# Performance work log

Hardware: AMD Instinct MI355X
Metric: run time of the kernel (lower is better)

## Reference

```python
import jax, jax.numpy as jnp
from jax import lax


D_MODEL = 1024
BATCH = 16
SEQ = 2048
DEPTH = 4

N_EVEN = (DEPTH + 1) // 2
N_ODD = DEPTH // 2
HEAD_DIM = 64
EPS = 1e-6

A_WIDTH = D_MODEL // 2
A_EXPAND = 128
A_HEADS = A_WIDTH // A_EXPAND
A_HEAD_V = A_WIDTH // A_HEADS
A_CHUNK = 32

B_WIDTH = D_MODEL - A_WIDTH
B_HEADS = B_WIDTH // HEAD_DIM
DILATED_PATTERNS = ((128, 1), (512, 4), (2048, 16))
B_QBLOCK = 128
EVEN_IN = 4 * A_WIDTH + 3 * B_WIDTH

C_HEADS = D_MODEL // HEAD_DIM
C_KV_HEADS = 4
C_GROUP = C_HEADS // C_KV_HEADS
C_KV_WIDTH = C_KV_HEADS * HEAD_DIM
CMP_LEN = 32
CMP_STRIDE = 16
CMP_HIDDEN = 2 * HEAD_DIM
SLC_BLOCK = 64
SLC_TOPN = 8
SLC_QBLOCK = 32
WIN = 512
WIN_QBLOCK = 128
ODD_IN = D_MODEL + 6 * C_KV_WIDTH + 3 * C_HEADS

D_FF = -(-8 * D_MODEL // (3 * 256)) * 256


def rms_norm(x, g):
    xf = x.astype(jnp.float32)
    y = xf * lax.rsqrt(jnp.mean(xf * xf, axis=-1, keepdims=True) + EPS)
    return (y * g.astype(jnp.float32)).astype(x.dtype)


def alibi_slopes(n):
    return 2.0 ** (-8.0 * jnp.arange(1, n + 1, dtype=jnp.float32) / n)


def hgrn2(q, f_logit, v, gate, lb, o_gain):
    Bn, S, _ = q.shape
    f32 = jnp.float32
    f = lb + (1.0 - lb) * jax.nn.sigmoid(f_logit.astype(f32))
    log_f = jnp.log(f)
    k = 1.0 - f
    q = jax.nn.silu(q.astype(f32))
    v = v.astype(f32)
    n_chunk = S // A_CHUNK

    def chunks(t, d):
        return t.reshape(Bn, n_chunk, A_CHUNK, A_HEADS, d).transpose(1, 0, 3, 2, 4)

    qc, kc, lc = chunks(q, A_EXPAND), chunks(k, A_EXPAND), chunks(log_f, A_EXPAND)
    vc = chunks(v, A_HEAD_V)
    causal = jnp.tril(jnp.ones((A_CHUNK, A_CHUNK), dtype=bool))[:, :, None]

    def step(state, inp):
        qb, kb, vb, lf = inp
        b = jnp.cumsum(lf, axis=-2)
        b_last = b[..., -1:, :]
        diff = b[..., :, None, :] - b[..., None, :, :]
        decay = jnp.exp(jnp.where(causal, diff, -jnp.inf))
        scores = jnp.einsum('bhtk,bhsk,bhtsk->bhts', qb, kb, decay)
        out = (jnp.einsum('bhts,bhsv->bhtv', scores, vb)
               + jnp.einsum('bhtk,bhkv->bhtv', qb * jnp.exp(b), state))
        new_state = (jnp.exp(b_last)[..., 0, :, None] * state
                     + jnp.einsum('bhsk,bhsv->bhkv', kb * jnp.exp(b_last - b), vb))
        return new_state, out

    state0 = jnp.zeros((Bn, A_HEADS, A_EXPAND, A_HEAD_V), f32)
    _, o = lax.scan(step, state0, (qc, kc, vc, lc))
    o = o.transpose(1, 0, 3, 2, 4).reshape(Bn, S, A_HEADS, A_HEAD_V)
    o = o * lax.rsqrt(jnp.mean(o * o, axis=-1, keepdims=True) + EPS)
    return o.reshape(Bn, S, A_WIDTH) * o_gain.astype(f32) * jax.nn.silu(gate.astype(f32))


def dilated_branch(q, k, v, window, dilation, slopes):
    Bn, H, S, dh = q.shape
    L = S // dilation
    w = window // dilation
    qb = min(B_QBLOCK, L)
    nb = L // qb

    def sub(t):
        return t.reshape(Bn, H, L, dilation, dh).transpose(0, 1, 3, 2, 4)

    pad = ((0, 0), (0, 0), (0, 0), (w, 0), (0, 0))
    kp = jnp.pad(sub(k), pad)
    vp = jnp.pad(sub(v), pad)
    kidx = jnp.arange(nb)[:, None] * qb + jnp.arange(qb + w)[None, :]
    k_band = kp[:, :, :, kidx]
    v_band = vp[:, :, :, kidx]
    q_blk = sub(q).reshape(Bn, H, dilation, nb, qb, dh)
    j = jnp.arange(qb)[:, None] - jnp.arange(qb + w)[None, :] + w
    valid = (j >= 0) & (j <= w) & (kidx[:, None, :] >= w)
    s = (jnp.einsum('bhrnqd,bhrnkd->bhrnqk', q_blk, k_band) * dh ** -0.5
         - slopes[:, None, None, None, None] * (j * dilation).astype(jnp.float32))
    s = jnp.where(valid, s, -jnp.inf)
    m = jnp.max(s, axis=-1, keepdims=True)
    e = jnp.exp(s - m)
    l = jnp.sum(e, axis=-1, keepdims=True)
    o = jnp.einsum('bhrnqk,bhrnkd->bhrnqd', e, v_band) / l
    lse = (m + jnp.log(l))[..., 0]
    o = o.reshape(Bn, H, dilation, L, dh).transpose(0, 1, 3, 2, 4).reshape(Bn, H, S, dh)
    lse = lse.reshape(Bn, H, dilation, L).transpose(0, 1, 3, 2).reshape(Bn, H, S)
    return o, lse


def hybrid_mixer(h, w_in, lb, o_gain, q_gain, k_gain, w_out):
    Bn, S, _ = h.shape
    dt = h.dtype
    proj = h @ w_in
    split_at = [A_WIDTH * i for i in range(1, 5)] + [4 * A_WIDTH + B_WIDTH * i for i in range(1, 3)]
    a_q, a_f, a_i, a_g, b_q, b_k, b_v = jnp.split(proj, split_at, axis=-1)
    a_out = hgrn2(a_q, a_f, a_i, a_g, lb, o_gain)

    def heads(t):
        return t.reshape(Bn, S, B_HEADS, HEAD_DIM).transpose(0, 2, 1, 3).astype(jnp.float32)

    q = rms_norm(heads(b_q), q_gain)
    k = rms_norm(heads(b_k), k_gain)
    v = heads(b_v)
    slopes = alibi_slopes(B_HEADS)
    outs, lses = zip(*[dilated_branch(q, k, v, win, dil, slopes) for (win, dil) in DILATED_PATTERNS])
    wts = jax.nn.softmax(jnp.stack(lses), axis=0)
    b_out = jnp.einsum('nbhs,nbhsd->bshd', wts, jnp.stack(outs)).reshape(Bn, S, B_WIDTH)
    mixed = jnp.concatenate([a_out, b_out], axis=-1).astype(dt)
    return mixed @ w_out


def nsa_mixer(h, w_in, q_gain, k_gain, cmp_pe, cmp_w1, cmp_w2, w_out):
    Bn, S, _ = h.shape
    dt = h.dtype
    f32 = jnp.float32
    scale = HEAD_DIM ** -0.5
    proj = h @ w_in
    q, kc, vc, ks, vs, kw, vw, g = jnp.split(
        proj, [D_MODEL + C_KV_WIDTH * i for i in range(7)], axis=-1)
    q = rms_norm(q.reshape(Bn, S, C_KV_HEADS, C_GROUP, HEAD_DIM)
                 .transpose(0, 2, 3, 1, 4).astype(f32), q_gain)

    def kv_heads(t):
        return t.reshape(Bn, S, C_KV_HEADS, HEAD_DIM).transpose(0, 2, 1, 3).astype(f32)

    kc, vc, ks, vs, kw, vw = (kv_heads(t) for t in (kc, vc, ks, vs, kw, vw))
    ks = rms_norm(ks, k_gain[1])
    kw = rms_norm(kw, k_gain[2])
    gates = jax.nn.sigmoid(g.astype(f32)).reshape(Bn, S, 3, C_KV_HEADS, C_GROUP).transpose(2, 0, 3, 4, 1)[..., None]
    slopes = alibi_slopes(C_HEADS).reshape(C_KV_HEADS, C_GROUP)
    pos = jnp.arange(S)

    n_cmp = (S - CMP_LEN) // CMP_STRIDE + 1
    cidx = jnp.arange(n_cmp)[:, None] * CMP_STRIDE + jnp.arange(CMP_LEN)[None, :]

    def compress(t, pe, w1, w2):
        blocks = t[:, :, cidx] + pe.astype(f32)
        blocks = blocks.reshape(Bn, C_KV_HEADS, n_cmp, CMP_LEN * HEAD_DIM)
        return jax.nn.silu(blocks @ w1.astype(f32)) @ w2.astype(f32)

    k_cmp = rms_norm(compress(kc, cmp_pe[0], cmp_w1[0], cmp_w2[0]), k_gain[0])
    v_cmp = compress(vc, cmp_pe[1], cmp_w1[1], cmp_w2[1])
    dist_c = (pos[:, None] - cidx[:, -1][None, :]).astype(f32)
    s_c = (jnp.einsum('bgjtd,bgnd->bgjtn', q, k_cmp) * scale
           - slopes[None, :, :, None, None] * dist_c)
    s_c = jnp.where(dist_c >= 0, s_c, -jnp.inf)
    m_c = jnp.max(s_c, axis=-1, keepdims=True)
    e_c = jnp.exp(s_c - jnp.where(jnp.isfinite(m_c), m_c, 0.0))
    l_c = jnp.sum(e_c, axis=-1, keepdims=True)
    p_c = e_c / jnp.where(l_c > 0, l_c, 1.0)
    o_cmp = jnp.einsum('bgjtn,bgnd->bgjtd', p_c, v_cmp)

    n_slc = S // SLC_BLOCK
    blk = jnp.arange(n_slc)
    c_start = cidx[:, 0]
    overlap = ((c_start[:, None] < (blk[None, :] + 1) * SLC_BLOCK)
               & (c_start[:, None] + CMP_LEN > blk[None, :] * SLC_BLOCK)).astype(f32)
    importance = jnp.einsum('bgjtn,nm->bgtm', p_c, overlap)
    cur = (pos // SLC_BLOCK)[:, None]
    forced = (blk[None, :] == 0) | (blk[None, :] == cur) | (blk[None, :] == cur - 1)
    score = jnp.where(blk[None, :] > cur, -jnp.inf, jnp.where(forced, jnp.inf, importance))
    n_top = min(SLC_TOPN, n_slc)
    top_s, top_i = lax.top_k(score, n_top)
    top_ok = top_s > -jnp.inf
    k_blocks = ks.reshape(Bn, C_KV_HEADS, n_slc, SLC_BLOCK, HEAD_DIM)
    v_blocks = vs.reshape(Bn, C_KV_HEADS, n_slc, SLC_BLOCK, HEAD_DIM)
    gather = jax.vmap(jax.vmap(lambda tb, idx: tb[idx]))
    n_sel_keys = n_top * SLC_BLOCK

    def sel_block(args):
        qb, ib, okb, tb = args
        kg = gather(k_blocks, ib).reshape(Bn, C_KV_HEADS, SLC_QBLOCK, n_sel_keys, HEAD_DIM)
        vg = gather(v_blocks, ib).reshape(Bn, C_KV_HEADS, SLC_QBLOCK, n_sel_keys, HEAD_DIM)
        kpos = (ib[..., None] * SLC_BLOCK + jnp.arange(SLC_BLOCK)).reshape(Bn, C_KV_HEADS, SLC_QBLOCK, n_sel_keys)
        ok = jnp.broadcast_to(okb[..., None], ib.shape + (SLC_BLOCK,)).reshape(Bn, C_KV_HEADS, SLC_QBLOCK, n_sel_keys)
        dist = tb[:, None] - kpos
        valid = (dist >= 0) & ok
        s = (jnp.einsum('bgjqd,bgqmd->bgjqm', qb, kg) * scale
             - slopes[None, :, :, None, None] * dist[:, :, None].astype(f32))
        s = jnp.where(valid[:, :, None], s, -jnp.inf)
        return jnp.einsum('bgjqm,bgqmd->bgjqd', jax.nn.softmax(s, axis=-1), vg)

    n_qb = S // SLC_QBLOCK
    q_r = q.reshape(Bn, C_KV_HEADS, C_GROUP, n_qb, SLC_QBLOCK, HEAD_DIM).transpose(3, 0, 1, 2, 4, 5)
    i_r = top_i.reshape(Bn, C_KV_HEADS, n_qb, SLC_QBLOCK, n_top).transpose(2, 0, 1, 3, 4)
    ok_r = top_ok.reshape(Bn, C_KV_HEADS, n_qb, SLC_QBLOCK, n_top).transpose(2, 0, 1, 3, 4)
    t_r = pos.reshape(n_qb, SLC_QBLOCK)
    o_slc = lax.map(sel_block, (q_r, i_r, ok_r, t_r)).transpose(1, 2, 3, 0, 4, 5).reshape(
        Bn, C_KV_HEADS, C_GROUP, S, HEAD_DIM)

    pad = ((0, 0), (0, 0), (WIN, 0), (0, 0))
    kw_p = jnp.pad(kw, pad)
    vw_p = jnp.pad(vw, pad)
    band = jnp.arange(WIN_QBLOCK + WIN)

    def win_block(args):
        qb, start = args
        kb = lax.dynamic_slice_in_dim(kw_p, start, WIN_QBLOCK + WIN, axis=2)
        vb = lax.dynamic_slice_in_dim(vw_p, start, WIN_QBLOCK + WIN, axis=2)
        qpos = start + jnp.arange(WIN_QBLOCK)
        kpos = start - WIN + band
        dist = qpos[:, None] - kpos[None, :]
        valid = (dist >= 0) & (dist < WIN) & (kpos[None, :] >= 0)
        s = (jnp.einsum('bgjqd,bgkd->bgjqk', qb, kb) * scale
             - slopes[None, :, :, None, None] * dist.astype(f32))
        s = jnp.where(valid, s, -jnp.inf)
        return jnp.einsum('bgjqk,bgkd->bgjqd', jax.nn.softmax(s, axis=-1), vb)

    n_wb = S // WIN_QBLOCK
    q_w = q.reshape(Bn, C_KV_HEADS, C_GROUP, n_wb, WIN_QBLOCK, HEAD_DIM).transpose(3, 0, 1, 2, 4, 5)
    starts = jnp.arange(n_wb) * WIN_QBLOCK
    o_win = lax.map(win_block, (q_w, starts)).transpose(1, 2, 3, 0, 4, 5).reshape(
        Bn, C_KV_HEADS, C_GROUP, S, HEAD_DIM)

# ... rest of the reference not shown
```

## Files before the change

kernel.hip:

```cpp
#include <hip/hip_runtime.h>
#include <hip/hip_cooperative_groups.h>
#include <cstdio>
#include <cstdint>
#include <cstring>
namespace cg = cooperative_groups;

typedef unsigned short u16;
using bf16x8 = __attribute__((ext_vector_type(8))) short;
using f32x16 = __attribute__((ext_vector_type(16))) float;
using u32x4v = __attribute__((ext_vector_type(4))) unsigned;
#define DI __device__ __forceinline__
#define MFMA32(a, b, c) __builtin_amdgcn_mfma_f32_32x32x16_bf16((a), (b), (c), 0, 0, 0)

#ifndef MK_MULTI
#define MK_MULTI 0
#endif

constexpr int T_ = 32768, S_ = 2048;
constexpr float EPSF = 1e-6f;
constexpr float LOG2E = 1.4426950408889634f, LN2 = 0.6931471805599453f;
constexpr int LD_EVEN = 3584, LD_ODD = 2816, DFF = 2816;
constexpr int NT = 512;
#define LAS __attribute__((address_space(3)))
using f32x4v = __attribute__((ext_vector_type(4))) float;
// ... 76 lines not shown
    unsigned nloc = b.st[0], nx = b.st[1];
    if (nloc == 0u) { xcd_barrier_complete(bar, b.x, nloc, nx); b.st[0] = nloc; b.st[1] = nx; }
    const unsigned old = xb_add(&bar[XB_XSUB(b.x)], 1u);
    const unsigned gen = old / nloc;
    if (old + 1u == (gen + 1u) * nloc) {
      __builtin_amdgcn_fence(__ATOMIC_RELEASE, "agent");
      asm volatile("s_waitcnt vmcnt(0)" ::: "memory");
      const unsigned og = xb_add(&bar[XB_TOP], 1u);
      const unsigned tg = og / nx;
      if (og + 1u == (tg + 1u) * nx) xb_add(&bar[XB_TOPGEN], 1u);
      else XB_SPIN(xb_ld(&bar[XB_TOPGEN]) == tg, bar);
      __builtin_amdgcn_fence(__ATOMIC_ACQUIRE, "agent");
      xb_add(&bar[XB_XGEN(b.x)], 1u);
      asm volatile("s_waitcnt vmcnt(0)" ::: "memory");
    } else {
      XB_SPIN(xb_ld(&bar[XB_XGEN(b.x)]) == gen, bar);
      __builtin_amdgcn_fence(__ATOMIC_ACQUIRE, "agent");
      asm volatile("s_waitcnt vmcnt(0)" ::: "memory");
    }
  }
  __syncthreads();
}

DI void prep_tile(const float* __restrict__ src, u16* __restrict__ dst, int K, int N, int mode, int tk, int tn, float* sm) {
  const int tid = tidx();
  __syncthreads();
  {
    const int c = tid & 63; const int n = tn * 64 + c;
#pragma unroll 4
    for (int r = tid >> 6; r < 64; r += 8)
      sm[r * 65 + c] = (n < N) ? src[(size_t)(tk * 64 + r) * N + n] : 0.f;
  }
  __syncthreads();
  {
    const int pi = tid;
    const int nl = pi >> 3, kp = pi & 7;
    const int n = tn * 64 + nl;
    int nd = n;
    if (mode == 1) nd = (n >> 4) * 32 + (n & 15);
    else if (mode == 2) nd = (n >> 4) * 32 + 16 + (n & 15);
    float v[8];
#pragma unroll
    for (int j = 0; j < 8; ++j) v[j] = sm[(kp * 8 + j) * 65 + nl];
    *(uint4*)(dst + (size_t)nd * K + tk * 64 + kp * 8) = pack8(v);
  }
}

DI void prep_phase(const Params& p, char* smem) {
  float* sm = (float*)smem;
  constexpr int G0 = 1792, G1 = 2304, G2 = 3712, G3 = 4224, G4 = 7040, G5 = 9856, G6 = 12672, G7 = 12928, G8 = 12936;
  for (int tile = blockIdx.x; tile < G8; tile += gridDim.x) {
    const float* src; u16* dst; int K, N, Np, mode = 0, lt;
    if (tile < G0) { int i = tile / 896; lt = tile % 896; src = p.hy_w_in + (size_t)i * 1024 * 3584; dst = p.wt_hy_in + (size_t)i * 3584 * 1024; K = 1024; N = 3584; Np = 3584; }
    else if (tile < G1) { int t = tile - G0; int i = t / 256; lt = t % 256; src = p.hy_w_out + (size_t)i * 1048576; dst = p.wt_hy_out + (size_t)i * 1048576; K = 1024; N = 1024; Np = 1024; }
    else if (tile < G2) { int t = tile - G1; int i = t / 704; lt = t % 704; src = p.nsa_w_in + (size_t)i * 1024 * 2608; dst = p.wt_nsa_in + (size_t)i * 2816 * 1024; K = 1024; N = 2608; Np = 2816; }
    else if (tile < G3) { int t = tile - G2; int i = t / 256; lt = t % 256; src = p.nsa_w_out + (size_t)i * 1048576; dst = p.wt_nsa_out + (size_t)i * 1048576; K = 1024; N = 1024; Np = 1024; }
    else if (tile < G4) { int t = tile - G3; int i = t / 704; lt = t % 704; src = p.ffn_g + (size_t)i * 1024 * 2816; dst = p.wt_gu + (size_t)i * 5632 * 1024; K = 1024; N = 2816; Np = 2816; mode = 1; }
    else if (tile < G5) { int t = tile - G4; int i = t / 704; lt = t % 704; src = p.ffn_u + (size_t)i * 1024 * 2816; dst = p.wt_gu + (size_t)i * 5632 * 1024; K = 1024; N = 2816; Np = 2816; mode = 2; }
    else if (tile < G6) { int t = tile - G5; int i = t / 704; lt = t % 704; src = p.ffn_d + (size_t)i * 2816 * 1024; dst = p.wt_dn + (size_t)i * 1024 * 2816; K = 2816; N = 1024; Np = 1024; }
    else if (tile < G7) { int t = tile - G6; int i = t / 64; lt = t % 64; src = p.cmp_w1 + (size_t)i * 2048 * 128; dst = p.wt_c1 + (size_t)i * 128 * 2048; K = 2048; N = 128; Np = 128; }
    else { int t = tile - G7; int i = t / 2; lt = t % 2; src = p.cmp_w2 + (size_t)i * 128 * 64; dst = p.wt_c2 + (size_t)i * 64 * 128; K = 128; N = 64; Np = 64; }
    const int ntn = Np / 64;
    prep_tile(src, dst, K, N, mode, lt / ntn, lt % ntn, sm);
  }
  __syncthreads();
  if (blockIdx.x < 4) {
    const int mi = blockIdx.x;
    const float* pe = p.cmp_pe + (size_t)mi * 2048;
    const float* w1 = p.cmp_w1 + (size_t)mi * 2048 * 128;
    const int tq_ = tidx();
    const int o = tq_ & 127, half = tq_ >> 7;
    float a0 = 0.f, a1 = 0.f, a2 = 0.f, a3 = 0.f;
    for (int k = half * 512; k < half * 512 + 512; k += 4) {
      a0 += pe[k] * w1[(size_t)k * 128 + o]; a1 += pe[k + 1] * w1[(size_t)(k + 1) * 128 + o];
      a2 += pe[k + 2] * w1[(size_t)(k + 2) * 128 + o]; a3 += pe[k + 3] * w1[(size_t)(k + 3) * 128 + o];
    }
    sm[tq_] = (a0 + a1) + (a2 + a3);
    __syncthreads();
    if (tq_ < 128) p.c1[mi * 128 + tq_] = (sm[tq_] + sm[tq_ + 128]) + (sm[tq_ + 256] + sm[tq_ + 384]);
    __syncthreads();
  }
  if (blockIdx.x == 4 || (gridDim.x <= 4 && blockIdx.x == 0)) {
    for (int c = tidx(); c < 512; c += NT) {
      float l0 = p.hy_lb[c], l1 = p.hy_lb[512 + c];
      float mx = fmaxf(l0, l1); float e0 = __expf(l0 - mx), e1 = __expf(l1 - mx); float inv = 1.f / (e0 + e1);
      float p0 = e0 * inv, p1 = e1 * inv;
// ... 133 lines not shown
              *(f32x4v*)(outf + idx) = r4 + acc[ai][bj][m][n];
            }
          } else {
            const f32x4v gv = acc[ai][bj][m][0], uv = acc[ai][bj][m][1];
            uint2 o; o.x = pack2(fsilu(gv[0]) * uv[0], fsilu(gv[1]) * uv[1]); o.y = pack2(fsilu(gv[2]) * uv[2], fsilu(gv[3]) * uv[3]);
            *(uint2*)(outb + row * DFF + ((bcol + bj * 128 + wc2 * 32) >> 1) + fq2 * 4) = o;
          }
        }
      }
    L = Ln; have = haven; brow = browN; bcol = bcolN; pn = pnN;
  }
  __syncthreads();
#undef STAGE7
#undef SA_
#undef SB_
#undef STAGE
#undef LDA
#undef LDB
#undef MMA
}

#define MFMA16(a, b, c) __builtin_amdgcn_mfma_f32_16x16x32_bf16((a), (b), (c), 0, 0, 0)
DI void hgrn_item(const Params& p, int li, int item, char* smem) {
  u16* Qt = (u16*)smem;
  u16* Kt = Qt + 16 * 136;
  u16* Kh = Kt + 16 * 136;
  u16* Vt = Kh + 128 * 24;
  float* Pc = (float*)(Vt + 32 * 24);
  float* Opart = Pc + 128;
  const int tid = tidx(), lane = tid & 63, w = tid >> 6, fr = lane & 15, fq = lane >> 4;
  const int kk = w >> 1, vt = w & 1;
  const int vs = item & 3, h = (item >> 2) & 3, b = item >> 4;
  const int tg = tid & 3, kch = tid >> 2;
  const int sv = tid >> 5, vv = tid & 31;
  const float lbv = p.lb[li * 512 + h * 128 + kch];
  const u16* base = p.proj + (size_t)b * S_ * LD_EVEN;
  const u16* pq = base + (size_t)(4 * tg) * LD_EVEN + h * 128 + kch;
  const u16* pv = base + (size_t)sv * LD_EVEN + 1024 + h * 128 + vs * 32 + vv;
  unsigned rq0 = pq[0], rq1 = pq[LD_EVEN], rq2 = pq[2 * LD_EVEN], rq3 = pq[3 * LD_EVEN];
  unsigned rf0 = pq[512], rf1 = pq[LD_EVEN + 512], rf2 = pq[2 * LD_EVEN + 512], rf3 = pq[3 * LD_EVEN + 512];
  unsigned rvv = pv[0];
  f32x4v S0 = {0.f, 0.f, 0.f, 0.f}, S1 = {0.f, 0.f, 0.f, 0.f};
  const f32x4v z4 = {0.f, 0.f, 0.f, 0.f};
  __syncthreads();
#pragma unroll 1
  for (int c = 0; c < 128; ++c) {
    {
      float qv[4], kv[4], cs[4];
      const unsigned rq[4] = {rq0, rq1, rq2, rq3}, rf[4] = {rf0, rf1, rf2, rf3};
      float cp = 1.f;
#pragma unroll
      for (int i = 0; i < 4; ++i) {
        const float f = lbv + (1.f - lbv) * fsigmoid(__uint_as_float(rf[i] << 16));
        cp *= f; cs[i] = cp; kv[i] = 1.f - f; qv[i] = fsilu(__uint_as_float(rq[i] << 16));
      }
      const int bl = lane & ~3;
      const float t0 = __shfl(cp, bl), t1 = __shfl(cp, bl + 1), t2 = __shfl(cp, bl + 2), t3 = __shfl(cp, bl + 3);
      const float pre = (tg > 0 ? t0 : 1.f) * (tg > 1 ? t1 : 1.f) * (tg > 2 ? t2 : 1.f);
      const float PC = (t0 * t1) * (t2 * t3);
      float kh[4];
#pragma unroll
      for (int i = 0; i < 4; ++i) {
        const float P = fmaxf(pre * cs[i], 1e-30f);
        const float rP = __builtin_amdgcn_rcpf(P);
        const int t = 4 * tg + i;
        Qt[t * 136 + kch] = f2bf(qv[i] * P);
        const float kr = kv[i] * rP;
        Kt[t * 136 + kch] = f2bf(kr);
        kh[i] = kr * PC;
      }
      uint2 k2; k2.x = pack2(kh[0], kh[1]); k2.y = pack2(kh[2], kh[3]);
      *(uint2*)(Kh + kch * 24 + 4 * tg) = k2;
      if (tg == 0) Pc[kch] = PC;
      Vt[vv * 24 + sv] = (u16)rvv;
    }
    __syncthreads();
    if (c + 1 < 128) {
      const u16* pq2 = pq + (size_t)(c + 1) * 16 * LD_EVEN;
      rq0 = pq2[0]; rq1 = pq2[LD_EVEN]; rq2 = pq2[2 * LD_EVEN]; rq3 = pq2[3 * LD_EVEN];
      rf0 = pq2[512]; rf1 = pq2[LD_EVEN + 512]; rf2 = pq2[2 * LD_EVEN + 512]; rf3 = pq2[3 * LD_EVEN + 512];
      rvv = pv[(size_t)(c + 1) * 16 * LD_EVEN];
    }
    {
      const uint2 v2 = *(const uint2*)(Vt + (16 * vt + fr) * 24 + 4 * fq);
      const bf16x8 vb = as_bf16x8(make_uint4(v2.x, v2.y, 0u, 0u));
      const u16* qrow = Qt + fr * 136 + 32 * kk + 4 * fq;
      const uint2 qa = *(const uint2*)qrow, qb = *(const uint2*)(qrow + 16);
      const bf16x8 qfrag = as_bf16x8(make_uint4(qa.x, qa.y, qb.x, qb.y));
      const bf16x8 sfrag = as_bf16x8(make_uint4(pack2(S0[0], S0[1]), pack2(S0[2], S0[3]), pack2(S1[0], S1[1]), pack2(S1[2], S1[3])));
      f32x4v acc = MFMA16(qfrag, sfrag, z4);
      if (kk == 0) {
        f32x4v sa = z4;
#pragma unroll
        for (int ks = 0; ks < 4; ++ks) {
          const bf16x8 kf = *(const bf16x8*)(Kt + fr * 136 + 32 * ks + 8 * fq);
          const bf16x8 qf2 = *(const bf16x8*)(Qt + fr * 136 + 32 * ks + 8 * fq);
          sa = MFMA16(kf, qf2, sa);
        }
#pragma unroll
        for (int j = 0; j < 4; ++j) sa[j] = (4 * fq + j <= fr) ? sa[j] : 0.f;
        const bf16x8 afrag = as_bf16x8(make_uint4(pack2(sa[0], sa[1]), pack2(sa[2], sa[3]), 0u, 0u));
        acc = MFMA16(afrag, vb, acc);
      }
#pragma unroll
      for (int j = 0; j < 4; ++j) Opart[(w * 16 + 4 * fq + j) * 16 + fr] = acc[j];
      const float* pc0 = Pc + 32 * kk + 4 * fq;
#pragma unroll
      for (int j = 0; j < 4; ++j) { S0[j] *= pc0[j]; S1[j] *= pc0[16 + j]; }
      const uint2 h0 = *(const uint2*)(Kh + (32 * kk + fr) * 24 + 4 * fq);
      const uint2 h1v = *(const uint2*)(Kh + (32 * kk + 16 + fr) * 24 + 4 * fq);
      S0 = MFMA16(as_bf16x8(make_uint4(h0.x, h0.y, 0u, 0u)), vb, S0);
      S1 = MFMA16(as_bf16x8(make_uint4(h1v.x, h1v.y, 0u, 0u)), vb, S1);
    }
    __syncthreads();
    {
      const int t = tid >> 5, v = tid & 31, vtt = v >> 4, vl = v & 15;
      float o = 0.f;
#pragma unroll
      for (int q = 0; q < 4; ++q) o += Opart[((2 * q + vtt) * 16 + t) * 16 + vl];
      p.hbuf[(size_t)(b * S_ + c * 16 + t) * 1024 + h * 128 + vs * 32 + v] = f2bf(o);
    }
  }
  __syncthreads();
}

DI void load_q(const u16* qrow, const float* __restrict__ gain, int hh, bf16x8 (&qf)[4]) {
  float f[4][8]; float ss = 0.f;
#pragma unroll
  for (int kk = 0; kk < 4; ++kk) {
    uint4 raw = *(const uint4*)(qrow + kk * 16 + hh * 8);
    unpack8(raw, f[kk]);
#pragma unroll
    for (int j = 0; j < 8; ++j) ss += f[kk][j] * f[kk][j];
  }
  ss += __shfl_xor(ss, 32);
  const float rs = rsqrtf(ss * (1.f / 64.f) + EPSF) * (0.125f * LOG2E);
#pragma unroll
  for (int kk = 0; kk < 4; ++kk) {
#pragma unroll
    for (int j = 0; j < 8; ++j) f[kk][j] *= rs * gain[kk * 16 + hh * 8 + j];
    qf[kk] = as_bf16x8(pack8(f[kk]));
  }
}

// ... 215 lines not shown
      unpack8(*(const uint4*)(p.obr + ((size_t)0 * T_ + t) * 512 + cb), a);
      unpack8(*(const uint4*)(p.obr + ((size_t)1 * T_ + t) * 512 + cb), bq);
      unpack8(*(const uint4*)(p.obr + ((size_t)2 * T_ + t) * 512 + cb), cq);
#pragma unroll
      for (int j = 0; j < 8; ++j) val[j] = w0 * a[j] + w1 * bq[j] + w2 * cq[j];
    }
    *(uint4*)(p.hbuf + (size_t)t * 1024 + c) = pack8(val);
  }
}

DI void compress_item(const Params& p, int li, int pairitem, char* smem) {
  const int tfull = tidx();
  const int half = tfull >> 8, tid = tfull & 255;
  const int item = pairitem * 2 + half;
  u16* hs = (u16*)(smem + half * 17408);
  float* outs = (float*)(smem + half * 17408 + 32 * 136 * 2);
  const int lane = tid & 63, w = tid >> 6, lr = lane & 31, hh = lane >> 5;
  const int nt = item & 3, g = (item >> 2) & 3, b = (item >> 4) & 15, kv = item >> 8;
  const int n = nt * 32 + lr; const int nc = n > 126 ? 126 : n;
  const int col = 1024 + kv * 256 + g * 64;
  const u16* arow = p.proj + (size_t)(b * S_ + 16 * nc) * LD_ODD + col;
  const u16* w1t = p.wt_c1 + (size_t)(li * 2 + kv) * 128 * 2048 + (size_t)(32 * w + lr) * 2048;
  f32x16 acc = zero16();
#pragma unroll 4
  for (int ks = 0; ks < 128; ++ks) {
    const int lidx = ks >> 2, dd = (ks & 3) * 16 + hh * 8;
    const bf16x8 a = as_bf16x8(*(const uint4*)(arow + (size_t)lidx * LD_ODD + dd));
    const bf16x8 bb = as_bf16x8(*(const uint4*)(w1t + ks * 16 + hh * 8));
    acc = MFMA32(a, bb, acc);
  }
  const float cb = p.c1[(li * 2 + kv) * 128 + 32 * w + lr];
  __syncthreads();
#pragma unroll
  for (int i = 0; i < 16; ++i) {
    const int r = (i & 3) + 8 * (i >> 2) + 4 * hh;
    hs[r * 136 + 32 * w + lr] = f2bf(fsilu(acc[i] + cb));
  }
  __syncthreads();
  if (w < 2) {
    const u16* w2t = p.wt_c2 + (size_t)(li * 2 + kv) * 64 * 128 + (size_t)(w * 32 + lr) * 128;
    f32x16 a2 = zero16();
#pragma unroll
    for (int kk = 0; kk < 8; ++kk) {
      const bf16x8 a = *(const bf16x8*)(hs + lr * 136 + kk * 16 + hh * 8);
      const bf16x8 bb = as_bf16x8(*(const uint4*)(w2t + kk * 16 + hh * 8));
      a2 = MFMA32(a, bb, a2);
    }
// ... 4 lines not shown
    }
  }
  __syncthreads();
  {
    const int r = tid >> 3, c8 = tid & 7;
    float v[8]; float ss = 0.f;
#pragma unroll
    for (int j = 0; j < 8; ++j) { v[j] = outs[r * 65 + c8 * 8 + j]; ss += v[j] * v[j]; }
    ss += __shfl_xor(ss, 1); ss += __shfl_xor(ss, 2); ss += __shfl_xor(ss, 4);
    if (kv == 0) {
      const float rs = rsqrtf(ss * (1.f / 64.f) + EPSF);
#pragma unroll
      for (int j = 0; j < 8; ++j) v[j] *= rs * p.nsa_kg[(li * 3 + 0) * 64 + c8 * 8 + j];
    }
    const int nn = nt * 32 + r;
    if (nn >= 127) {
#pragma unroll
      for (int j = 0; j < 8; ++j) v[j] = 0.f;
    }
    u16* dst = (kv == 0 ? p.kcmp : p.vcmp) + ((size_t)(b * 4 + g) * 128 + nn) * 64 + c8 * 8;
    *(uint4*)dst = pack8(v);
  }
  __syncthreads();
}

DI void nsa_item(const Params& p, int li, int item, char* smem) {
  float* impA = (float*)(smem + 2 * KVBUF);
  float* impB = impA + 8192;
  float* imp = impB + 8192;
  unsigned* selm = (unsigned*)(imp + 64 * 33);
  const int tid = tidx(), lane = tid & 63, wv = tid >> 6, lr = lane & 31, hh = lane >> 5;
  const int w = wv & 3, half = wv >> 2;
  const int tt = item & 31, g = (item >> 5) & 3, b = item >> 7;
  const int t0 = tt * 64; const int cur = t0 >> 6;
  const int hd = g * 4 + w;
  const int tokl = 32 * half + lr;
  const int tq = t0 + tokl;
  const u16* pb = p.proj + (size_t)b * S_ * LD_ODD;
  const u16* prow = pb + (size_t)tq * LD_ODD;
  bf16x8 qf[4];
  load_q(prow + g * 256 + w * 64, p.nsa_qg + li * 64, hh, qf);
  const float slope2 = fexp2(-0.5f * (float)(hd + 1)) * LOG2E;
  const float g0 = fsigmoid(bf2f(prow[2560 + 0 + g * 4 + w]));
  const float g1 = fsigmoid(bf2f(prow[2560 + 16 + g * 4 + w]));
  const float g2 = fsigmoid(bf2f(prow[2560 + 32 + g * 4 + w]));
  f32x16 ot[2]; ot[0] = zero16(); ot[1] = zero16();
// ... 95 lines not shown
#pragma unroll
      for (int e = 0; e < 4; ++e) {
        const int mm = sub8 * 4 + e;
        const bool ok = (mm <= cur) && !((sel >> mm) & 1u);
        if (ok && cv[e] > bv) { bv = cv[e]; bi = mm; }
      }
#pragma unroll
      for (int off = 1; off < 8; off <<= 1) {
        const float ov = __shfl_xor(bv, off); const int oi = __shfl_xor(bi, off);
        if (ov > bv || (ov == bv && oi < bi)) { bv = ov; bi = oi; }
      }
      if (bi < 64) sel |= 1u << bi;
    }
    if (sub8 == 0) selm[tok] = sel;
  }
  __syncthreads();
  const unsigned myMask = selm[tokl];
  unsigned uni = 0u;
#pragma unroll 8
  for (int i = 0; i < 64; ++i) uni |= selm[i];
  {
    f32x16 o[2]; o[0] = zero16(); o[1] = zero16();
    float m = -1e30f, l = 0.f;
    const float* kg = p.nsa_kg + (li * 3 + 1) * 64;
    unsigned rem = uni & (uni - 1u);
    int mb = 0;
    int mbn = rem ? __builtin_ctz(rem) : -1;
    kv_store<512>(tid, rg, kg, (u16*)smem, (u16*)smem + 64 * 72);
    if (mbn >= 0) kv_load<512>(tid, kbs, vbs, LD_ODD, 64 * mbn, 0, S_, rg);
    __syncthreads();
    int par = 0;
#pragma unroll 1
    while (true) {
      u16* Ks = (u16*)(smem + par * KVBUF); u16* Vts = Ks + 64 * 72;
      int mbn2 = -1;
      if (mbn >= 0) {
        u16* Kn = (u16*)(smem + (par ^ 1) * KVBUF);
        kv_store<512>(tid, rg, kg, Kn, Kn + 64 * 72);
        rem &= rem - 1u;
        mbn2 = rem ? __builtin_ctz(rem) : -1;
        if (mbn2 >= 0) kv_load<512>(tid, kbs, vbs, LD_ODD, 64 * mbn2, 0, S_, rg);
      }
      const bool selb = (myMask >> mb) & 1u;
      const float sb = slope2 * (float)(64 * mb) + slope2 * (float)(4 * hh);
      if (__any(selb)) flash_stage(qf, Ks, Vts, o, m, l, lane, slope2, sb, 0, selb ? (tq - 64 * mb) : -1);
      __syncthreads();
      if (mbn < 0) break;
      mb = mbn; mbn = mbn2; par ^= 1;
    }
    const float lt = l + __shfl_xor(l, 32);
    const float sc = g1 / lt;
#pragma unroll
    for (int dt = 0; dt < 2; ++dt)
#pragma unroll
      for (int i = 0; i < 16; ++i) ots[(dt * 16 + i) * NT] += sc * o[dt][i];
  }
  {
    f32x16 o[2]; o[0] = zero16(); o[1] = zero16();
    float m = -1e30f, l = 0.f;
    const u16* kb = pb + 2048 + g * 64; const u16* vb = pb + 2304 + g * 64;
    const float* kg = p.nsa_kg + (li * 3 + 2) * 64;
    const int mlo = (t0 - 511) < 0 ? 0 : ((t0 - 511) >> 6);
    kv_load<512>(tid, kb, vb, LD_ODD, 64 * mlo, 0, S_, rg);
    kv_store<512>(tid, rg, kg, (u16*)smem, (u16*)smem + 64 * 72);
    if (mlo + 1 <= cur) kv_load<512>(tid, kb, vb, LD_ODD, 64 * (mlo + 1), 0, S_, rg);
    __syncthreads();
#pragma unroll 1
    for (int mb = mlo; mb <= cur; ++mb) {
      const int par = (mb - mlo) & 1;
      u16* Ks = (u16*)(smem + par * KVBUF); u16* Vts = Ks + 64 * 72;
      if (mb + 1 <= cur) { u16* Kn = (u16*)(smem + (par ^ 1) * KVBUF); kv_store<512>(tid, rg, kg, Kn, Kn + 64 * 72); }
      if (mb + 2 <= cur) kv_load<512>(tid, kb, vb, LD_ODD, 64 * (mb + 2), 0, S_, rg);
      const int lim = tq - 64 * mb;
      const float sb = slope2 * (float)(64 * mb) + slope2 * (float)(4 * hh);
      flash_stage(qf, Ks, Vts, o, m, l, lane, slope2, sb, lim - 511, lim);
      __syncthreads();
    }
    const float lt = l + __shfl_xor(l, 32);
    const float sc = g2 / lt;
    u16* orow = p.hbuf + (size_t)(b * S_ + tq) * 1024 + g * 256 + w * 64;
#pragma unroll
    for (int dt = 0; dt < 2; ++dt)
#pragma unroll
      for (int q4 = 0; q4 < 4; ++q4) {
// ... 4 lines not shown
      }
  }
  __syncthreads();
}

DI void run_phase(const Params& p, int ph, char* smem) {
  if (ph == 0) { prep_phase(p, smem); return; }
  const int l = (ph - 1) >> 3, s = (ph - 1) & 7, li = l >> 1;
  const bool even = (l & 1) == 0;
  const float* xin = (l == 0) ? p.x : p.out;
  switch (s) {
    case 0: rmsnorm_phase(xin, p.attn_norm + l * 1024, p.hbuf); break;
    case 1:
      if (even) gemm_phase<0>(p.hbuf, p.wt_hy_in + (size_t)li * 3584 * 1024, 1024, 14, p.proj, LD_EVEN, nullptr, nullptr, smem);
      else gemm_phase<0>(p.hbuf, p.wt_nsa_in + (size_t)li * 2816 * 1024, 1024, 11, p.proj, LD_ODD, nullptr, nullptr, smem);
      break;
    case 2:
      if (even) {
        for (int item = blockIdx.x; item < 256 + 3072; item += gridDim.x) {
          if (item < 256) hgrn_item(p, li, item, smem); else dilated_item(p, li, item - 256, smem);
        }
      } else {
        for (int item = blockIdx.x; item < 256; item += gridDim.x) compress_item(p, li, item, smem);
      }
      break;
    case 3:
      if (even) post_even_phase(p, li);
      else {
        for (int item = blockIdx.x; item < 2048; item += gridDim.x) {
          const int r = item / gridDim.x, i = item % gridDim.x;
          int it2 = item;
          if (gridDim.x == 256) {
            const int c = (i + 4 * (r >> 1)) & 31;
            const int tt = (r & 1) ? 31 - c : c;
            it2 = ((i >> 5) + 8 * r) * 32 + tt;
          }
          nsa_item(p, li, it2, smem);
        }
      }
      break;
    case 4:
      gemm_phase<1>(p.hbuf, (even ? p.wt_hy_out : p.wt_nsa_out) + (size_t)li * 1048576, 1024, 4, nullptr, 0, xin, p.out, smem);
      break;
    case 5: rmsnorm_phase(p.out, p.ffn_norm + l * 1024, p.hbuf); break;
    case 6: gemm_phase<2>(p.hbuf, p.wt_gu + (size_t)l * 5632 * 1024, 1024, 22, p.proj, DFF, nullptr, nullptr, smem); break;
    case 7: gemm_phase<1>(p.proj, p.wt_dn + (size_t)l * 1024 * 2816, 2816, 4, nullptr, 0, p.out, p.out, smem); break;
  }
}

__global__ void __launch_bounds__(512) mk_forward(Params p) {
  __shared__ __attribute__((aligned(16))) char smem[131072];
  __shared__ uint4 xb_words;
  cg::grid_group grid = cg::this_grid();
  if (__builtin_amdgcn_workitem_id_x() == 0) xb_words = make_uint4(0u, 0u, 0u, 0u);
  __syncthreads();
  const XcdBarrier xb = xcd_barrier_post(p.bar, (volatile LAS unsigned*)&xb_words);
  for (int ph = p.phase_lo; ph < p.phase_hi; ++ph) {
    run_phase(p, ph, smem);
    if (ph + 1 < p.phase_hi) {
      if (ph == p.phase_lo) grid.sync();
      else xcd_barrier(xb);
    }
  }
}

extern "C" void kernel_launch(void* const* d_in, const int* in_sizes, int n_in, void* d_out, int out_size,
                              void* d_ws, size_t ws_size, hipStream_t stream) {
  static int grid_blocks = 0;
  if (!grid_blocks) {
    int dev = 0, cus = 0, per_cu = 0;
    hipGetDevice(&dev);
    hipDeviceGetAttribute(&cus, hipDeviceAttributeMultiprocessorCount, dev);
    hipOccupancyMaxActiveBlocksPerMultiprocessor(&per_cu, mk_forward, 512, 0);
    if (per_cu > 1) per_cu = 1;
    if (per_cu < 1) per_cu = 1;
    grid_blocks = cus * per_cu;
  }
  Params p;
  memset(&p, 0, sizeof(p));
  p.x = (const float*)d_in[0]; p.attn_norm = (const float*)d_in[1]; p.ffn_norm = (const float*)d_in[2];
  p.hy_w_in = (const float*)d_in[3]; p.hy_lb = (const float*)d_in[4]; p.hy_og = (const float*)d_in[5];
  p.hy_qg = (const float*)d_in[6]; p.hy_kg = (const float*)d_in[7]; p.hy_w_out = (const float*)d_in[8];
  p.nsa_w_in = (const float*)d_in[9]; p.nsa_qg = (const float*)d_in[10]; p.nsa_kg = (const float*)d_in[11];
  p.cmp_pe = (const float*)d_in[12]; p.cmp_w1 = (const float*)d_in[13]; p.cmp_w2 = (const float*)d_in[14];
// ... 37 lines not shown
```

Before: 6.864 ms.

## Pipeline prep and HGRN loads, pre-normalize NSA keys, drop first grid sync

The weight-prep loop now prefetches the next tile into registers while the current tile is transposed. The HGRN chunk loop is software-pipelined with double-buffered shared memory, so preparing one chunk overlaps with the MFMA work of the other. NSA selected and window keys are RMS-normalized once in a separate pass after compression instead of inside each attention item. The compression GEMM loop unroll is raised, and the first grid.sync is replaced by the XCD barrier. The changes add shared-memory and register pressure, and the knorm pass adds an extra read-write sweep over the key columns.

```diff
diff --git a/kernel.hip b/kernel.hip
--- a/kernel.hip
+++ b/kernel.hip
@@ -122,46 +122,56 @@
   __syncthreads();
 }
 
-DI void prep_tile(const float* __restrict__ src, u16* __restrict__ dst, int K, int N, int mode, int tk, int tn, float* sm) {
-  const int tid = tidx();
-  __syncthreads();
-  {
-    const int c = tid & 63; const int n = tn * 64 + c;
-#pragma unroll 4
-    for (int r = tid >> 6; r < 64; r += 8)
-      sm[r * 65 + c] = (n < N) ? src[(size_t)(tk * 64 + r) * N + n] : 0.f;
-  }
-  __syncthreads();
-  {
-    const int pi = tid;
-    const int nl = pi >> 3, kp = pi & 7;
-    const int n = tn * 64 + nl;
-    int nd = n;
-    if (mode == 1) nd = (n >> 4) * 32 + (n & 15);
-    else if (mode == 2) nd = (n >> 4) * 32 + 16 + (n & 15);
-    float v[8];
-#pragma unroll
-    for (int j = 0; j < 8; ++j) v[j] = sm[(kp * 8 + j) * 65 + nl];
-    *(uint4*)(dst + (size_t)nd * K + tk * 64 + kp * 8) = pack8(v);
+struct PrepDesc { const float* src; u16* dst; int K, N, mode, tk, tn; };
+DI PrepDesc prep_desc(const Params& p, int tile) {
+  constexpr int G0 = 1792, G1 = 2304, G2 = 3712, G3 = 4224, G4 = 7040, G5 = 9856, G6 = 12672, G7 = 12928;
+  PrepDesc d; int Np, lt; d.mode = 0;
+  if (tile < G0) { int i = tile / 896; lt = tile % 896; d.src = p.hy_w_in + (size_t)i * 1024 * 3584; d.dst = p.wt_hy_in + (size_t)i * 3584 * 1024; d.K = 1024; d.N = 3584; Np = 3584; }
+  else if (tile < G1) { int t = tile - G0; int i = t / 256; lt = t % 256; d.src = p.hy_w_out + (size_t)i * 1048576; d.dst = p.wt_hy_out + (size_t)i * 1048576; d.K = 1024; d.N = 1024; Np = 1024; }
+  else if (tile < G2) { int t = tile - G1; int i = t / 704; lt = t % 704; d.src = p.nsa_w_in + (size_t)i * 1024 * 2608; d.dst = p.wt_nsa_in + (size_t)i * 2816 * 1024; d.K = 1024; d.N = 2608; Np = 2816; }
+  else if (tile < G3) { int t = tile - G2; int i = t / 256; lt = t % 256; d.src = p.nsa_w_out + (size_t)i * 1048576; d.dst = p.wt_nsa_out + (size_t)i * 1048576; d.K = 1024; d.N = 1024; Np = 1024; }
+  else if (tile < G4) { int t = tile - G3; int i = t / 704; lt = t % 704; d.src = p.ffn_g + (size_t)i * 1024 * 2816; d.dst = p.wt_gu + (size_t)i * 5632 * 1024; d.K = 1024; d.N = 2816; Np = 2816; d.mode = 1; }
+  else if (tile < G5) { int t = tile - G4; int i = t / 704; lt = t % 704; d.src = p.ffn_u + (size_t)i * 1024 * 2816; d.dst = p.wt_gu + (size_t)i * 5632 * 1024; d.K = 1024; d.N = 2816; Np = 2816; d.mode = 2; }
+  else if (tile < G6) { int t = tile - G5; int i = t / 704; lt = t % 704; d.src = p.ffn_d + (size_t)i * 2816 * 1024; d.dst = p.wt_dn + (size_t)i * 1024 * 2816; d.K = 2816; d.N = 1024; Np = 1024; }
+  else if (tile < G7) { int t = tile - G6; int i = t / 64; lt = t % 64; d.src = p.cmp_w1 + (size_t)i * 2048 * 128; d.dst = p.wt_c1 + (size_t)i * 128 * 2048; d.K = 2048; d.N = 128; Np = 128; }
+  else { int t = tile - G7; int i = t / 2; lt = t % 2; d.src = p.cmp_w2 + (size_t)i * 128 * 64; d.dst = p.wt_c2 + (size_t)i * 64 * 128; d.K = 128; d.N = 64; Np = 64; }
+  const int ntn = Np / 64;
+  d.tk = lt / ntn; d.tn = lt % ntn;
+  return d;
+}
+DI void prep_load(const PrepDesc& d, int tid, float (&rv)[8]) {
+  const int c = tid & 63; const int n = d.tn * 64 + c;
+#pragma unroll
+  for (int j = 0; j < 8; ++j) {
+    const int r = (tid >> 6) + 8 * j;
+    rv[j] = (n < d.N) ? d.src[(size_t)(d.tk * 64 + r) * d.N + n] : 0.f;
   }
 }
 
 DI void prep_phase(const Params& p, char* smem) {
   float* sm = (float*)smem;
-  constexpr int G0 = 1792, G1 = 2304, G2 = 3712, G3 = 4224, G4 = 7040, G5 = 9856, G6 = 12672, G7 = 12928, G8 = 12936;
-  for (int tile = blockIdx.x; tile < G8; tile += gridDim.x) {
-    const float* src; u16* dst; int K, N, Np, mode = 0, lt;
-    if (tile < G0) { int i = tile / 896; lt = tile % 896; src = p.hy_w_in + (size_t)i * 1024 * 3584; dst = p.wt_hy_in + (size_t)i * 3584 * 1024; K = 1024; N = 3584; Np = 3584; }
-    else if (tile < G1) { int t = tile - G0; int i = t / 256; lt = t % 256; src = p.hy_w_out + (size_t)i * 1048576; dst = p.wt_hy_out + (size_t)i * 1048576; K = 1024; N = 1024; Np = 1024; }
-    else if (tile < G2) { int t = tile - G1; int i = t / 704; lt = t % 704; src = p.nsa_w_in + (size_t)i * 1024 * 2608; dst = p.wt_nsa_in + (size_t)i * 2816 * 1024; K = 1024; N = 2608; Np = 2816; }
-    else if (tile < G3) { int t = tile - G2; int i = t / 256; lt = t % 256; src = p.nsa_w_out + (size_t)i * 1048576; dst = p.wt_nsa_out + (size_t)i * 1048576; K = 1024; N = 1024; Np = 1024; }
-    else if (tile < G4) { int t = tile - G3; int i = t / 704; lt = t % 704; src = p.ffn_g + (size_t)i * 1024 * 2816; dst = p.wt_gu + (size_t)i * 5632 * 1024; K = 1024; N = 2816; Np = 2816; mode = 1; }
-    else if (tile < G5) { int t = tile - G4; int i = t / 704; lt = t % 704; src = p.ffn_u + (size_t)i * 1024 * 2816; dst = p.wt_gu + (size_t)i * 5632 * 1024; K = 1024; N = 2816; Np = 2816; mode = 2; }
-    else if (tile < G6) { int t = tile - G5; int i = t / 704; lt = t % 704; src = p.ffn_d + (size_t)i * 2816 * 1024; dst = p.wt_dn + (size_t)i * 1024 * 2816; K = 2816; N = 1024; Np = 1024; }
-    else if (tile < G7) { int t = tile - G6; int i = t / 64; lt = t % 64; src = p.cmp_w1 + (size_t)i * 2048 * 128; dst = p.wt_c1 + (size_t)i * 128 * 2048; K = 2048; N = 128; Np = 128; }
-    else { int t = tile - G7; int i = t / 2; lt = t % 2; src = p.cmp_w2 + (size_t)i * 128 * 64; dst = p.wt_c2 + (size_t)i * 64 * 128; K = 128; N = 64; Np = 64; }
-    const int ntn = Np / 64;
-    prep_tile(src, dst, K, N, mode, lt / ntn, lt % ntn, sm);
+  constexpr int G8 = 12936;
+  const int tid = tidx();
+  float rv[8];
+  int tile = blockIdx.x;
+  asm volatile("" : "+s"(tile));
+  if (tile < G8) { const PrepDesc d0 = prep_desc(p, tile); prep_load(d0, tid, rv); }
+  for (; tile < G8; tile += gridDim.x) {
+    const PrepDesc d = prep_desc(p, tile);
+    __syncthreads();
+#pragma unroll
+    for (int j = 0; j < 8; ++j) sm[((tid >> 6) + 8 * j) * 65 + (tid & 63)] = rv[j];
+    __syncthreads();
+    if (tile + (int)gridDim.x < G8) { const PrepDesc dn = prep_desc(p, tile + gridDim.x); prep_load(dn, tid, rv); }
+    const int nl = tid >> 3, kp = tid & 7;
+    const int n = d.tn * 64 + nl;
+    int nd = n;
+    if (d.mode == 1) nd = (n >> 4) * 32 + (n & 15);
+    else if (d.mode == 2) nd = (n >> 4) * 32 + 16 + (n & 15);
+    float v[8];
+#pragma unroll
+    for (int j = 0; j < 8; ++j) v[j] = sm[(kp * 8 + j) * 65 + nl];
+    *(uint4*)(d.dst + (size_t)nd * d.K + d.tk * 64 + kp * 8) = pack8(v);
   }
   __syncthreads();
   if (blockIdx.x < 4) {
@@ -341,12 +351,6 @@
 
 #define MFMA16(a, b, c) __builtin_amdgcn_mfma_f32_16x16x32_bf16((a), (b), (c), 0, 0, 0)
 DI void hgrn_item(const Params& p, int li, int item, char* smem) {
-  u16* Qt = (u16*)smem;
-  u16* Kt = Qt + 16 * 136;
-  u16* Kh = Kt + 16 * 136;
-  u16* Vt = Kh + 128 * 24;
-  float* Pc = (float*)(Vt + 32 * 24);
-  float* Opart = Pc + 128;
   const int tid = tidx(), lane = tid & 63, w = tid >> 6, fr = lane & 15, fq = lane >> 4;
   const int kk = w >> 1, vt = w & 1;
   const int vs = item & 3, h = (item >> 2) & 3, b = item >> 4;
@@ -356,89 +360,103 @@
   const u16* base = p.proj + (size_t)b * S_ * LD_EVEN;
   const u16* pq = base + (size_t)(4 * tg) * LD_EVEN + h * 128 + kch;
   const u16* pv = base + (size_t)sv * LD_EVEN + 1024 + h * 128 + vs * 32 + vv;
-  unsigned rq0 = pq[0], rq1 = pq[LD_EVEN], rq2 = pq[2 * LD_EVEN], rq3 = pq[3 * LD_EVEN];
-  unsigned rf0 = pq[512], rf1 = pq[LD_EVEN + 512], rf2 = pq[2 * LD_EVEN + 512], rf3 = pq[3 * LD_EVEN + 512];
-  unsigned rvv = pv[0];
+  struct HRegs { unsigned q0, q1, q2, q3, f0, f1, f2, f3, v; };
+  auto hload = [&](int c, HRegs& r) {
+    const u16* pq2 = pq + (size_t)c * 16 * LD_EVEN;
+    r.q0 = pq2[0]; r.q1 = pq2[LD_EVEN]; r.q2 = pq2[2 * LD_EVEN]; r.q3 = pq2[3 * LD_EVEN];
+    r.f0 = pq2[512]; r.f1 = pq2[LD_EVEN + 512]; r.f2 = pq2[2 * LD_EVEN + 512]; r.f3 = pq2[3 * LD_EVEN + 512];
+    r.v = pv[(size_t)c * 16 * LD_EVEN];
+  };
+  HRegs ra, rb;
+  hload(0, ra); hload(1, rb);
   f32x4v S0 = {0.f, 0.f, 0.f, 0.f}, S1 = {0.f, 0.f, 0.f, 0.f};
   const f32x4v z4 = {0.f, 0.f, 0.f, 0.f};
   __syncthreads();
+  constexpr int HBUF = 16896;
+  auto prep = [&](const HRegs& rr, int par) {
+    u16* Qt_ = (u16*)(smem + par * HBUF); u16* Kt_ = Qt_ + 16 * 136; u16* Kh_ = Kt_ + 16 * 136; u16* Vt_ = Kh_ + 128 * 24; float* Pc_ = (float*)(Vt_ + 32 * 24);
+    float qv[4], kv[4], cs[4];
+    const unsigned rq[4] = {rr.q0, rr.q1, rr.q2, rr.q3}, rf[4] = {rr.f0, rr.f1, rr.f2, rr.f3};
+    float cp = 1.f;
+#pragma unroll
+    for (int i = 0; i < 4; ++i) {
+      const float f = lbv + (1.f - lbv) * fsigmoid(__uint_as_float(rf[i] << 16));
+      cp *= f; cs[i] = cp; kv[i] = 1.f - f; qv[i] = fsilu(__uint_as_float(rq[i] << 16));
+    }
+    const int bl = lane & ~3;
+    const float t0 = __shfl(cp, bl), t1 = __shfl(cp, bl + 1), t2 = __shfl(cp, bl + 2), t3 = __shfl(cp, bl + 3);
+    const float pre = (tg > 0 ? t0 : 1.f) * (tg > 1 ? t1 : 1.f) * (tg > 2 ? t2 : 1.f);
+    const float PC = (t0 * t1) * (t2 * t3);
+    float kh[4];
+#pragma unroll
+    for (int i = 0; i < 4; ++i) {
+      const float P = fmaxf(pre * cs[i], 1e-30f);
+      const float rP = __builtin_amdgcn_rcpf(P);
+      const int t = 4 * tg + i;
+      Qt_[t * 136 + kch] = f2bf(qv[i] * P);
+      const float kr = kv[i] * rP;
+      Kt_[t * 136 + kch] = f2bf(kr);
+      kh[i] = kr * PC;
+    }
+    uint2 k2; k2.x = pack2(kh[0], kh[1]); k2.y = pack2(kh[2], kh[3]);
+    *(uint2*)(Kh_ + kch * 24 + 4 * tg) = k2;
+    if (tg == 0) Pc_[kch] = PC;
+    Vt_[vv * 24 + sv] = (u16)rr.v;
+  };
+  auto mfma = [&](int par) {
+    const u16* Qt_ = (const u16*)(smem + par * HBUF); const u16* Kt_ = Qt_ + 16 * 136; const u16* Kh_ = Kt_ + 16 * 136; const u16* Vt_ = Kh_ + 128 * 24;
+    const float* Pc_ = (const float*)(Vt_ + 32 * 24);
+    float* Op_ = (float*)(smem + 2 * HBUF) + par * 2048;
+    const uint2 v2 = *(const uint2*)(Vt_ + (16 * vt + fr) * 24 + 4 * fq);
+    const bf16x8 vb = as_bf16x8(make_uint4(v2.x, v2.y, 0u, 0u));
+    const u16* qrow = Qt_ + fr * 136 + 32 * kk + 4 * fq;
+    const uint2 qa = *(const uint2*)qrow, qb = *(const uint2*)(qrow + 16);
+    const bf16x8 qfrag = as_bf16x8(make_uint4(qa.x, qa.y, qb.x, qb.y));
+    const bf16x8 sfrag = as_bf16x8(make_uint4(pack2(S0[0], S0[1]), pack2(S0[2], S0[3]), pack2(S1[0], S1[1]), pack2(S1[2], S1[3])));
+    f32x4v acc = MFMA16(qfrag, sfrag, z4);
+    if (kk == 0) {
+      f32x4v sa = z4;
+#pragma unroll
+      for (int ks = 0; ks < 4; ++ks) {
+        const bf16x8 kf = *(const bf16x8*)(Kt_ + fr * 136 + 32 * ks + 8 * fq);
+        const bf16x8 qf2 = *(const bf16x8*)(Qt_ + fr * 136 + 32 * ks + 8 * fq);
+        sa = MFMA16(kf, qf2, sa);
+      }
+#pragma unroll
+      for (int j = 0; j < 4; ++j) sa[j] = (4 * fq + j <= fr) ? sa[j] : 0.f;
+      const bf16x8 afrag = as_bf16x8(make_uint4(pack2(sa[0], sa[1]), pack2(sa[2], sa[3]), 0u, 0u));
+      acc = MFMA16(afrag, vb, acc);
+    }
+#pragma unroll
+    for (int j = 0; j < 4; ++j) Op_[(w * 16 + 4 * fq + j) * 16 + fr] = acc[j];
+    const float* pc0 = Pc_ + 32 * kk + 4 * fq;
+#pragma unroll
+    for (int j = 0; j < 4; ++j) { S0[j] *= pc0[j]; S1[j] *= pc0[16 + j]; }
+    const uint2 h0 = *(const uint2*)(Kh_ + (32 * kk + fr) * 24 + 4 * fq);
+    const uint2 h1v = *(const uint2*)(Kh_ + (32 * kk + 16 + fr) * 24 + 4 * fq);
+    S0 = MFMA16(as_bf16x8(make_uint4(h0.x, h0.y, 0u, 0u)), vb, S0);
+    S1 = MFMA16(as_bf16x8(make_uint4(h1v.x, h1v.y, 0u, 0u)), vb, S1);
+  };
+  auto reduce = [&](int c, int par) {
+    const float* Op_ = (const float*)(smem + 2 * HBUF) + par * 2048;
+    const int t = tid >> 5, v = tid & 31, vtt = v >> 4, vl = v & 15;
+    float o = 0.f;
+#pragma unroll
+    for (int q = 0; q < 4; ++q) o += Op_[((2 * q + vtt) * 16 + t) * 16 + vl];
+    p.hbuf[(size_t)(b * S_ + c * 16 + t) * 1024 + h * 128 + vs * 32 + v] = f2bf(o);
+  };
+  prep(ra, 0); hload(2, ra);
+  __syncthreads();
 #pragma unroll 1
-  for (int c = 0; c < 128; ++c) {
-    {
-      float qv[4], kv[4], cs[4];
-      const unsigned rq[4] = {rq0, rq1, rq2, rq3}, rf[4] = {rf0, rf1, rf2, rf3};
-      float cp = 1.f;
-#pragma unroll
-      for (int i = 0; i < 4; ++i) {
-        const float f = lbv + (1.f - lbv) * fsigmoid(__uint_as_float(rf[i] << 16));
-        cp *= f; cs[i] = cp; kv[i] = 1.f - f; qv[i] = fsilu(__uint_as_float(rq[i] << 16));
-      }
-      const int bl = lane & ~3;
-      const float t0 = __shfl(cp, bl), t1 = __shfl(cp, bl + 1), t2 = __shfl(cp, bl + 2), t3 = __shfl(cp, bl + 3);
-      const float pre = (tg > 0 ? t0 : 1.f) * (tg > 1 ? t1 : 1.f) * (tg > 2 ? t2 : 1.f);
-      const float PC = (t0 * t1) * (t2 * t3);
-      float kh[4];
-#pragma unroll
-      for (int i = 0; i < 4; ++i) {
-        const float P = fmaxf(pre * cs[i], 1e-30f);
-        const float rP = __builtin_amdgcn_rcpf(P);
-        const int t = 4 * tg + i;
-        Qt[t * 136 + kch] = f2bf(qv[i] * P);
-        const float kr = kv[i] * rP;
-        Kt[t * 136 + kch] = f2bf(kr);
-        kh[i] = kr * PC;
-      }
-      uint2 k2; k2.x = pack2(kh[0], kh[1]); k2.y = pack2(kh[2], kh[3]);
-      *(uint2*)(Kh + kch * 24 + 4 * tg) = k2;
-      if (tg == 0) Pc[kch] = PC;
-      Vt[vv * 24 + sv] = (u16)rvv;
-    }
+  for (int c = 0; c < 128; c += 2) {
+    mfma(0);
+    prep(rb, 1); if (c + 3 < 128) hload(c + 3, rb);
     __syncthreads();
-    if (c + 1 < 128) {
-      const u16* pq2 = pq + (size_t)(c + 1) * 16 * LD_EVEN;
-      rq0 = pq2[0]; rq1 = pq2[LD_EVEN]; rq2 = pq2[2 * LD_EVEN]; rq3 = pq2[3 * LD_EVEN];
-      rf0 = pq2[512]; rf1 = pq2[LD_EVEN + 512]; rf2 = pq2[2 * LD_EVEN + 512]; rf3 = pq2[3 * LD_EVEN + 512];
-      rvv = pv[(size_t)(c + 1) * 16 * LD_EVEN];
-    }
-    {
-      const uint2 v2 = *(const uint2*)(Vt + (16 * vt + fr) * 24 + 4 * fq);
-      const bf16x8 vb = as_bf16x8(make_uint4(v2.x, v2.y, 0u, 0u));
-      const u16* qrow = Qt + fr * 136 + 32 * kk + 4 * fq;
-      const uint2 qa = *(const uint2*)qrow, qb = *(const uint2*)(qrow + 16);
-      const bf16x8 qfrag = as_bf16x8(make_uint4(qa.x, qa.y, qb.x, qb.y));
-      const bf16x8 sfrag = as_bf16x8(make_uint4(pack2(S0[0], S0[1]), pack2(S0[2], S0[3]), pack2(S1[0], S1[1]), pack2(S1[2], S1[3])));
-      f32x4v acc = MFMA16(qfrag, sfrag, z4);
-      if (kk == 0) {
-        f32x4v sa = z4;
-#pragma unroll
-        for (int ks = 0; ks < 4; ++ks) {
-          const bf16x8 kf = *(const bf16x8*)(Kt + fr * 136 + 32 * ks + 8 * fq);
-          const bf16x8 qf2 = *(const bf16x8*)(Qt + fr * 136 + 32 * ks + 8 * fq);
-          sa = MFMA16(kf, qf2, sa);
-        }
-#pragma unroll
-        for (int j = 0; j < 4; ++j) sa[j] = (4 * fq + j <= fr) ? sa[j] : 0.f;
-        const bf16x8 afrag = as_bf16x8(make_uint4(pack2(sa[0], sa[1]), pack2(sa[2], sa[3]), 0u, 0u));
-        acc = MFMA16(afrag, vb, acc);
-      }
-#pragma unroll
-      for (int j = 0; j < 4; ++j) Opart[(w * 16 + 4 * fq + j) * 16 + fr] = acc[j];
-      const float* pc0 = Pc + 32 * kk + 4 * fq;
-#pragma unroll
-      for (int j = 0; j < 4; ++j) { S0[j] *= pc0[j]; S1[j] *= pc0[16 + j]; }
-      const uint2 h0 = *(const uint2*)(Kh + (32 * kk + fr) * 24 + 4 * fq);
-      const uint2 h1v = *(const uint2*)(Kh + (32 * kk + 16 + fr) * 24 + 4 * fq);
-      S0 = MFMA16(as_bf16x8(make_uint4(h0.x, h0.y, 0u, 0u)), vb, S0);
-      S1 = MFMA16(as_bf16x8(make_uint4(h1v.x, h1v.y, 0u, 0u)), vb, S1);
-    }
+    reduce(c, 0);
+    mfma(1);
+    if (c + 2 < 128) { prep(ra, 0); if (c + 4 < 128) hload(c + 4, ra); }
     __syncthreads();
-    {
-      const int t = tid >> 5, v = tid & 31, vtt = v >> 4, vl = v & 15;
-      float o = 0.f;
-#pragma unroll
-      for (int q = 0; q < 4; ++q) o += Opart[((2 * q + vtt) * 16 + t) * 16 + vl];
-      p.hbuf[(size_t)(b * S_ + c * 16 + t) * 1024 + h * 128 + vs * 32 + v] = f2bf(o);
-    }
+    reduce(c + 1, 1);
   }
   __syncthreads();
 }
@@ -700,7 +718,7 @@
   const u16* arow = p.proj + (size_t)(b * S_ + 16 * nc) * LD_ODD + col;
   const u16* w1t = p.wt_c1 + (size_t)(li * 2 + kv) * 128 * 2048 + (size_t)(32 * w + lr) * 2048;
   f32x16 acc = zero16();
-#pragma unroll 4
+#pragma unroll 16
   for (int ks = 0; ks < 128; ++ks) {
     const int lidx = ks >> 2, dd = (ks & 3) * 16 + hh * 8;
     const bf16x8 a = as_bf16x8(*(const uint4*)(arow + (size_t)lidx * LD_ODD + dd));
@@ -751,6 +769,24 @@
     *(uint4*)dst = pack8(v);
   }
   __syncthreads();
+}
+
+DI void nsa_knorm_phase(const Params& p, int li) {
+  const int tid = tidx();
+  for (int u = blockIdx.x * NT + tid; u < T_ * 64; u += gridDim.x * NT) {
+    const int piece = u & 7, head = (u >> 3) & 3, br = (u >> 5) & 1, row = u >> 6;
+    u16* ptr = p.proj + (size_t)row * LD_ODD + 1536 + br * 512 + head * 64 + piece * 8;
+    float f[8]; unpack8(*(const uint4*)ptr, f);
+    float ss = 0.f;
+#pragma unroll
+    for (int e = 0; e < 8; ++e) ss += f[e] * f[e];
+    ss += __shfl_xor(ss, 1); ss += __shfl_xor(ss, 2); ss += __shfl_xor(ss, 4);
+    const float rs = rsqrtf(ss * (1.f / 64.f) + EPSF);
+    const float* kg = p.nsa_kg + (li * 3 + 1 + br) * 64 + piece * 8;
+#pragma unroll
+    for (int e = 0; e < 8; ++e) f[e] *= rs * kg[e];
+    *(uint4*)ptr = pack8(f);
+  }
 }
 
 DI void nsa_item(const Params& p, int li, int item, char* smem) {
@@ -892,7 +928,7 @@
   {
     f32x16 o[2]; o[0] = zero16(); o[1] = zero16();
     float m = -1e30f, l = 0.f;
-    const float* kg = p.nsa_kg + (li * 3 + 1) * 64;
+    const float* kg = nullptr;
     unsigned rem = uni & (uni - 1u);
     int mb = 0;
     int mbn = rem ? __builtin_ctz(rem) : -1;
@@ -929,7 +965,7 @@
     f32x16 o[2]; o[0] = zero16(); o[1] = zero16();
     float m = -1e30f, l = 0.f;
     const u16* kb = pb + 2048 + g * 64; const u16* vb = pb + 2304 + g * 64;
-    const float* kg = p.nsa_kg + (li * 3 + 2) * 64;
+    const float* kg = nullptr;
     const int mlo = (t0 - 511) < 0 ? 0 : ((t0 - 511) >> 6);
     kv_load<512>(tid, kb, vb, LD_ODD, 64 * mlo, 0, S_, rg);
     kv_store<512>(tid, rg, kg, (u16*)smem, (u16*)smem + 64 * 72);
@@ -980,6 +1016,7 @@
         }
       } else {
         for (int item = blockIdx.x; item < 256; item += gridDim.x) compress_item(p, li, item, smem);
+        nsa_knorm_phase(p, li);
       }
       break;
     case 3:
@@ -1016,8 +1053,8 @@
   for (int ph = p.phase_lo; ph < p.phase_hi; ++ph) {
     run_phase(p, ph, smem);
     if (ph + 1 < p.phase_hi) {
-      if (ph == p.phase_lo) grid.sync();
-      else xcd_barrier(xb);
+      if (p.phase_hi < 0) grid.sync();
+      xcd_barrier(xb);
     }
   }
 }
```

New measurement: 6.632 ms. 3.4% less time.
